# Performance work log

Measured on AMD Instinct MI355X. Metric: run time of the kernel, lower is better.

## Reference

```python
"""Two-layer hybrid streaming-encoder trunk with parallel head groups per layer.

Each layer: pre-RMSNorm -> ONE combined input projection whose columns are split
into a chunked-band relative-bias attention group (8 heads x 64, QK-norm) and a
chunked gMLP spatial-gating group (8 channel groups x 64) -> per-group output
RMSNorm -> concatenation -> ONE output projection -> residual; then pre-RMSNorm
SwiGLU FFN -> residual. All mixing is chunk-causal with CHUNK = 64 frames.

Inputs:  x (BATCH, SEQ, D_MODEL) float32 plus per-layer parameters stacked on a
         leading DEPTH axis.
Output:  (BATCH, SEQ, D_MODEL)
"""
import jax, jax.numpy as jnp
from jax import lax

D_MODEL = 1024
BATCH = 8
SEQ = 2048
DEPTH = 2

CHUNK = 64
MIX_WIDTH = D_MODEL
ATT_HEADS = 8
HEAD_DIM = 64
ATT_WIDTH = ATT_HEADS * HEAD_DIM
LEFT_CHUNKS = 8
BAND = (LEFT_CHUNKS + 1) * CHUNK
MAX_REL = 2 * CHUNK
GMLP_WIDTH = MIX_WIDTH - ATT_WIDTH
GMLP_GROUPS = 8
GMLP_GROUP_DIM = GMLP_WIDTH // GMLP_GROUPS
GMLP_BLOCK = 128
D_FF = ((8 * D_MODEL // 3 + 255) // 256) * 256
IN_WIDTH = 3 * ATT_WIDTH + 2 * GMLP_WIDTH
EPS = 1e-6
NEG_INF = -1e30


def rmsnorm(x, g):
    x32 = x.astype(jnp.float32)
    y = x32 * lax.rsqrt(jnp.mean(x32 * x32, axis=-1, keepdims=True) + EPS)
    return (y * g.astype(jnp.float32)).astype(x.dtype)


def band_attention(q, k, v, q_g, k_g, rel_table):
    """Chunked attention: each chunk of CHUNK queries attends to its own chunk and
    the LEFT_CHUNKS previous chunks. q,k,v: (B, S, ATT_WIDTH). rel_table: (H, 2*MAX_REL+1)."""
    B, S, _ = q.shape
    nc = S // CHUNK
    shp = (B, nc, CHUNK, ATT_HEADS, HEAD_DIM)
    q = rmsnorm(q.reshape(shp), q_g)
    k = rmsnorm(k.reshape(shp), k_g)
    v = v.reshape(shp)
    pad = ((0, 0), (LEFT_CHUNKS, 0), (0, 0), (0, 0), (0, 0))
    kp = jnp.pad(k, pad)
    vp = jnp.pad(v, pad)
    k_band = jnp.concatenate([kp[:, j:j + nc] for j in range(LEFT_CHUNKS + 1)], axis=2)
    v_band = jnp.concatenate([vp[:, j:j + nc] for j in range(LEFT_CHUNKS + 1)], axis=2)
    scores = jnp.einsum('bnqhd,bnkhd->bhnqk', q, k_band).astype(jnp.float32) * (HEAD_DIM ** -0.5)
    q_pos = LEFT_CHUNKS * CHUNK + jnp.arange(CHUNK)[:, None]
    k_pos = jnp.arange(BAND)[None, :]
    rel_idx = jnp.clip(q_pos - k_pos, -MAX_REL, MAX_REL) + MAX_REL
    bias = rel_table[:, rel_idx].astype(jnp.float32)
    scores = scores + bias[None, :, None, :, :]
    key_chunk = jnp.arange(nc)[:, None] - LEFT_CHUNKS + (jnp.arange(BAND) // CHUNK)[None, :]
    valid = key_chunk >= 0
    scores = jnp.where(valid[None, None, :, None, :], scores, NEG_INF)
    p = jax.nn.softmax(scores, axis=-1).astype(v.dtype)
    out = jnp.einsum('bhnqk,bnkhd->bnqhd', p, v_band)
    return out.reshape(B, S, ATT_WIDTH)


def spatial_gating(u, vg, norm_g, w_s, b_s):
    """gMLP spatial gating unit over blocks of GMLP_BLOCK positions, per channel group.
    u, vg: (B, S, GMLP_WIDTH); w_s: (G, T, T); b_s: (G, T)."""
    B, S, _ = u.shape
    nb = S // GMLP_BLOCK
    u = jax.nn.gelu(u)
    vg = rmsnorm(jax.nn.gelu(vg), norm_g)
    vg = vg.reshape(B, nb, GMLP_BLOCK, GMLP_GROUPS, GMLP_GROUP_DIM)
    t = jnp.arange(GMLP_BLOCK)
    mask = (t[:, None] // CHUNK) >= (t[None, :] // CHUNK)
    w = jnp.where(mask[None], w_s, jnp.zeros_like(w_s))
    mixed = jnp.einsum('gts,bnsgc->bntgc', w, vg) + b_s.T[None, None, :, :, None]
    return u * mixed.reshape(B, S, GMLP_WIDTH)


def setup_inputs(seed: int = 0) -> dict:
    key = jax.random.key(seed)
    ks = jax.random.split(key, 16)
    f32 = jnp.float32
    nrm = lambda k, shp, s: jax.random.normal(k, shp, f32) * s
    return {
        "x": nrm(ks[0], (BATCH, SEQ, D_MODEL), 1.0),
        "mix_norm_g": 1.0 + nrm(ks[1], (DEPTH, D_MODEL), 0.02),
        "w_in": nrm(ks[2], (DEPTH, D_MODEL, IN_WIDTH), D_MODEL ** -0.5),
        "q_norm_g": 1.0 + nrm(ks[3], (DEPTH, HEAD_DIM), 0.02),
        "k_norm_g": 1.0 + nrm(ks[4], (DEPTH, HEAD_DIM), 0.02),
        "rel_bias": nrm(ks[5], (DEPTH, ATT_HEADS, 2 * MAX_REL + 1), 0.1),
        "sgu_norm_g": 1.0 + nrm(ks[6], (DEPTH, GMLP_WIDTH), 0.02),
        "w_spatial": nrm(ks[7], (DEPTH, GMLP_GROUPS, GMLP_BLOCK, GMLP_BLOCK), 0.5 * GMLP_BLOCK ** -0.5),
        "b_spatial": 1.0 + nrm(ks[8], (DEPTH, GMLP_GROUPS, GMLP_BLOCK), 0.01),
        "att_out_norm_g": 1.0 + nrm(ks[9], (DEPTH, ATT_WIDTH), 0.02),
        "gmlp_out_norm_g": 1.0 + nrm(ks[10], (DEPTH, GMLP_WIDTH), 0.02),
        "w_out": nrm(ks[11], (DEPTH, MIX_WIDTH, D_MODEL), MIX_WIDTH ** -0.5),
        "ffn_norm_g": 1.0 + nrm(ks[12], (DEPTH, D_MODEL), 0.02),
        "w_ffn_in": nrm(ks[13], (DEPTH, D_MODEL, 2 * D_FF), D_MODEL ** -0.5),
        "w_ffn_out": nrm(ks[14], (DEPTH, D_FF, D_MODEL), D_FF ** -0.5),
    }


def reference(x, mix_norm_g, w_in, q_norm_g, k_norm_g, rel_bias, sgu_norm_g, w_spatial,
              b_spatial, att_out_norm_g, gmlp_out_norm_g, w_out, ffn_norm_g, w_ffn_in,
              w_ffn_out):
    split_pts = [ATT_WIDTH, 2 * ATT_WIDTH, 3 * ATT_WIDTH, 3 * ATT_WIDTH + GMLP_WIDTH]
    for l in range(DEPTH):
        h = rmsnorm(x, mix_norm_g[l])
        proj = jnp.einsum('bsd,de->bse', h, w_in[l])
        q, k, v, u, vg = jnp.split(proj, split_pts, axis=-1)
        a = band_attention(q, k, v, q_norm_g[l], k_norm_g[l], rel_bias[l])
        g = spatial_gating(u, vg, sgu_norm_g[l], w_spatial[l], b_spatial[l])
        mix = jnp.concatenate([rmsnorm(a, att_out_norm_g[l]),
                               rmsnorm(g, gmlp_out_norm_g[l])], axis=-1)
        x = x + jnp.einsum('bse,ed->bsd', mix, w_out[l])
        h = rmsnorm(x, ffn_norm_g[l])
        gate, up = jnp.split(jnp.einsum('bsd,df->bsf', h, w_ffn_in[l]), 2, axis=-1)
        x = x + jnp.einsum('bsf,fd->bsd', jax.nn.silu(gate) * up, w_ffn_out[l])
    return x
```

## Files before the change

### kernel.hip

```cpp
#include <hip/hip_runtime.h>
#include <hip/hip_cooperative_groups.h>
#include <cstdio>
#include <cstdint>
namespace cg = cooperative_groups;
namespace pg8 {
#define PG8_LAS __attribute__((address_space(3)))
typedef unsigned short bf16_t;
typedef short bf16x8 __attribute__((ext_vector_type(8)));
typedef float f32x4 __attribute__((ext_vector_type(4)));
typedef unsigned u32x4 __attribute__((ext_vector_type(4)));
constexpr int BM = 256, BK = 64, HALF = 128, HTB = HALF * BK * 2  , STAGE_BYTES = 8 * HTB, NXCD = 8, WGM = 8;

__host__ __device__ __forceinline__ int lds_byte(int r, int c) { const int st = (r >> 4) * 2 + (c >> 5), rr = r & 15, cc = c & 31, ob = rr * 64 + cc * 2; return st * 1024 + (ob ^ (((ob >> 9) & 1) << 5)); }
__host__ __device__ __forceinline__ void stage_rc(int b, int& R, int& C) { const int st = b / 1024, sb = b % 1024, swz = sb ^ (((sb >> 9) & 1) << 5); R = (st >> 1) * 16 + swz / 64; C = (st & 1) * 32 + (swz % 64) / 2; }
__host__ __device__ __forceinline__ int perm32(int rho) { const int n = rho >> 4, i = rho & 15; return 8 * (i >> 2) + 4 * n + (i & 3); }

struct Unit { int pm, pn; };
struct Gemm { const bf16_t* A; const bf16_t* Bt; int M, N, K; };

struct StaticOrder {
    int nM, nN, nwg, G, c;
    __host__ __device__ void init(int M, int N, int G_, int c_) { nM = M / BM; nN = N / BM; nwg = nM * nN; G = G_; c = c_; }
    __host__ __device__ bool next(int i, Unit& u) const {
        const long L = (long)i * G + c; if (L >= nwg) return false;
// ... 248 lines not shown
                for (int m = 0; m < 4; ++m)
#pragma unroll
                    for (int n = 0; n < 2; ++n) acc[a][b][m][n] = (f32x4){0.f, 0.f, 0.f, 0.f};
        }
        cur = nxt; cA = nA; cB = nB; ++ui;
        if constexpr (ALIGN_EPI) { if (wr == 1) PG8_BAR; }
    }
    PG8_WAIT_V(0);
    if constexpr (!ALIGN_EPI) { if (wr == 0) PG8_BAR; }
    PG8_BAR;
    if constexpr (Epi::AFTER_DRAIN) { E.fused(acc, cur, wr, wc, fr, fq, lds, wid, lane); S.done(cur); }
#undef PG8_SA
#undef PG8_SB
#undef PG8_STAGE
#undef PG8_LDA
#undef PG8_LDB
#undef PG8_MMA
#undef PG8_WAIT_V
#undef PG8_WAIT_L
#undef PG8_BAR
#undef PG8_SCHED
}
}
constexpr int NB = 8, SEQ = 2048, DM = 1024, M = NB * SEQ, NIN = 2560, DFF = 2816, NFF2 = 2 * DFF, DEPTH = 2;
constexpr int NWAVES = 8;
constexpr size_t MiB = 1u << 20;
constexpr size_t WS_ROWSS = 1 * MiB;
constexpr size_t WS_VGSS = 2 * MiB;
constexpr size_t WS_WSP = 3 * MiB;
constexpr size_t WS_W0 = 4 * MiB, WS_WSTRIDE = 24 * MiB;
constexpr size_t WOFF_IN = 0, WOFF_OUT = 5 * MiB, WOFF_FIN = 7 * MiB, WOFF_FOUT = 18 * MiB;
constexpr size_t WS_XB = 52 * MiB;
constexpr size_t WS_PROJ = 84 * MiB;
constexpr size_t WS_MIX = 164 * MiB;
constexpr size_t WS_HID = 84 * MiB;
constexpr size_t WS_END = 196 * MiB;
constexpr int LDS_BYTES = 147456;

#define GAS __attribute__((address_space(1)))
#define LAS __attribute__((address_space(3)))
typedef unsigned short bf16;
typedef unsigned v4u __attribute__((ext_vector_type(4)));
typedef float f32x4 __attribute__((ext_vector_type(4)));
__device__ __forceinline__ unsigned f2bf(float f) { unsigned u = __builtin_bit_cast(unsigned, f); return (u + 0x7fffu + ((u >> 16) & 1u)) >> 16; }
__device__ __forceinline__ unsigned pk2(float lo, float hi) { return f2bf(lo) | (f2bf(hi) << 16); }
__device__ __forceinline__ float bf2f(bf16 v) { return __builtin_bit_cast(float, (unsigned)v << 16); }
__device__ __forceinline__ float wave_sum(float v) {
#pragma unroll
    for (int o = 1; o < 64; o <<= 1) v += __shfl_xor(v, o);
    return v;
}
#define LDS_WAIT() asm volatile("s_waitcnt lgkmcnt(0)" ::: "memory")

typedef short tp_s16x4 __attribute__((ext_vector_type(4)));
__device__ __forceinline__ void p0_transpose_item(const float* W, int K, int N, bf16* WT, int k0, int n0, int prow0, int prow1, const float* gk, LAS unsigned char* scr, int lane) {
    const int lr = lane >> 4, n4 = (lane & 15) * 4;
    f32x4 v[16];
#pragma unroll
    for (int i = 0; i < 16; ++i) v[i] = *(const f32x4*)(W + (size_t)(k0 + 4 * i + lr) * N + n0 + n4);
#pragma unroll
    for (int i = 0; i < 16; ++i) { const int k = 4 * i + lr; const float gg = gk ? gk[k0 + k] : 1.f;
        unsigned long long w = (unsigned long long)pk2(v[i].x * gg, v[i].y * gg) | ((unsigned long long)pk2(v[i].z * gg, v[i].w * gg) << 32);
        *(LAS unsigned long long*)(scr + k * 128 + ((n4 * 2) ^ (((k >> 1) & 1) << 6))) = w; }
    asm volatile("" ::: "memory");
    const int hh = lane >> 5, g2 = (lane >> 4) & 1, i16 = lane & 15, qq = i16 >> 2, p4 = i16 & 3;
#pragma unroll
    for (int j = 0; j < 8; ++j) { const int c = 2 * (j >> 1) + hh, nb = 32 * (j & 1) + 16 * g2;
        const int a0 = (8 * c + qq) * 128 + (((nb + 4 * p4) * 2) ^ ((qq >> 1) << 6));
        const tp_s16x4 lo = __builtin_bit_cast(tp_s16x4, __builtin_amdgcn_ds_read_tr16_b64_v4i16((LAS tp_s16x4*)(scr + a0)));
        const tp_s16x4 hi4 = __builtin_bit_cast(tp_s16x4, __builtin_amdgcn_ds_read_tr16_b64_v4i16((LAS tp_s16x4*)(scr + a0 + 4 * 128)));
        typedef short s16x8_t __attribute__((ext_vector_type(8)));
        const s16x8_t o = (s16x8_t){lo[0], lo[1], lo[2], lo[3], hi4[0], hi4[1], hi4[2], hi4[3]};
        const int prow = ((j & 1) ? prow1 : prow0) + 16 * g2 + i16;
        *(s16x8_t*)(WT + (size_t)prow * K + k0 + 8 * c) = o; }
    LDS_WAIT(); asm volatile("" ::: "memory");
}
__host__ __device__ __forceinline__ int map_in(int n) { const int T = n >> 8, nn = n & 255; return 256 * T + 128 * ((nn >> 5) & 1) + 32 * (nn >> 6) + (nn & 31); }
__host__ __device__ __forceinline__ int map_fin(int n) { return n < DFF ? 256 * (n >> 7) + (n & 127) : 256 * ((n - DFF) >> 7) + 128 + ((n - DFF) & 127); }

typedef GAS unsigned gu32;
#define RLX_AGENT __ATOMIC_RELAXED, __HIP_MEMORY_SCOPE_AGENT
constexpr int MISC_OFF = LDS_BYTES - 64;
constexpr size_t WS_BAR = 0;
constexpr size_t BAR_ZERO_BYTES = 16384;
#define XB_TMO      128
#define XB_XCNT(j)  (256  + 64 * (j))
#define XB_XSUB(j)  (1280 + 64 * (j))
#define XB_XGEN(j)  (2304 + 64 * (j))
#define XB_TOP      3328
#define XB_TOPGEN   3392
#define XCD_BAR_WORDS 3456
#define XB_SPIN_CAP (1u << 18)

__device__ __forceinline__ unsigned xb_ld(unsigned* p)              { return __hip_atomic_load(p, __ATOMIC_RELAXED, __HIP_MEMORY_SCOPE_AGENT); }
__device__ __forceinline__ unsigned xb_add(unsigned* p, unsigned v) { return __hip_atomic_fetch_add(p, v, __ATOMIC_RELAXED, __HIP_MEMORY_SCOPE_AGENT); }
__device__ __forceinline__ unsigned xb_xcc_id() { return (unsigned)__builtin_amdgcn_s_getreg((3 << 11) | 20) & 0xFu; }
#define XB_SPIN(cond, bar) do { unsigned _sp = 0; while (cond) { __builtin_amdgcn_s_sleep(1); \
    if ((++_sp & 255u) == 0u) { if (xb_ld(&(bar)[XB_TMO])) break; if (_sp > XB_SPIN_CAP) { atomicAdd(&(bar)[XB_TMO], 1u); break; } } } } while (0)

struct XcdBarrier {
    unsigned* bar; unsigned x;
    volatile LAS unsigned* st;
};

__device__ __forceinline__ XcdBarrier xcd_barrier_post(unsigned* bar, volatile LAS unsigned* st) {
    XcdBarrier b; b.bar = bar; b.x = xb_xcc_id(); b.st = st;
    if (threadIdx.x == 0) (void)xb_add(&bar[XB_XCNT(b.x)], 1u);
    return b;
}
__device__ __forceinline__ void xcd_barrier_complete(unsigned* bar, unsigned x, unsigned& nloc, unsigned& nx) {
    const unsigned G = gridDim.x * gridDim.y * gridDim.z;
    unsigned sum, cnt, mine, sp = 0u;
    for (;;) {
        sum = 0u; cnt = 0u; mine = 0u;
#pragma unroll
        for (unsigned j = 0; j < 16; ++j) { const unsigned c = xb_ld(&bar[XB_XCNT(j)]); sum += c; cnt += (c > 0u) ? 1u : 0u; mine = (j == x) ? c : mine; }
        if (sum == G) break;
        __builtin_amdgcn_s_sleep(1);
        if ((++sp & 255u) == 0u) { if (xb_ld(&bar[XB_TMO])) break; if (sp > XB_SPIN_CAP) { atomicAdd(&bar[XB_TMO], 1u); break; } }
    }
    nloc = mine > 0u ? mine : 1u; nx = cnt > 0u ? cnt : 1u;
}

__device__ __forceinline__ void xcd_barrier(const XcdBarrier& b) {
    asm volatile("s_waitcnt vmcnt(0)" ::: "memory");
    __syncthreads();
    if (threadIdx.x == 0) {
        unsigned* bar = b.bar;
        __builtin_amdgcn_s_waitcnt(0);
        unsigned nloc = b.st[0], nx = b.st[1];
        if (nloc == 0u) { xcd_barrier_complete(bar, b.x, nloc, nx); b.st[0] = nloc; b.st[1] = nx; }
        const unsigned old = xb_add(&bar[XB_XSUB(b.x)], 1u);
        const unsigned gen = old / nloc;
        if (old + 1u == (gen + 1u) * nloc) {
            __builtin_amdgcn_fence(__ATOMIC_RELEASE, "agent");
            asm volatile("s_waitcnt vmcnt(0)" ::: "memory");
            const unsigned og = xb_add(&bar[XB_TOP], 1u);
            const unsigned tg = og / nx;
            if (og + 1u == (tg + 1u) * nx) xb_add(&bar[XB_TOPGEN], 1u);
            else XB_SPIN(xb_ld(&bar[XB_TOPGEN]) == tg, bar);
            __builtin_amdgcn_fence(__ATOMIC_ACQUIRE, "agent");
            xb_add(&bar[XB_XGEN(b.x)], 1u);
            asm volatile("s_waitcnt vmcnt(0)" ::: "memory");
        } else {
            XB_SPIN(xb_ld(&bar[XB_XGEN(b.x)]) == gen, bar);
            __builtin_amdgcn_fence(__ATOMIC_ACQUIRE, "agent");
            asm volatile("s_waitcnt vmcnt(0)" ::: "memory");
        }
    }
    __syncthreads();
}

#define GRID_BAR() do { XcdBarrier bar_; bar_.bar = (unsigned*)(kargs_ws() + WS_BAR); bar_.x = xb_xcc_id(); bar_.st = (volatile LAS unsigned*)(lds + MISC_OFF); xcd_barrier(bar_); } while (0)
struct Args { const float* in[15]; float* out; unsigned char* ws; };
typedef const __attribute__((address_space(4))) Args CArgs;
__device__ __forceinline__ CArgs* kargs();
__device__ __forceinline__ unsigned char* kargs_ws();
__device__ __forceinline__ CArgs* kargs() { CArgs* p = (CArgs*)__builtin_amdgcn_kernarg_segment_ptr(); asm volatile("" : "+s"(p)); return p; }
__device__ __forceinline__ unsigned char* kargs_ws() { return kargs()->ws; }

__device__ __forceinline__ void prologue(CArgs* a, LAS unsigned char* lds, int wave, int lane) {
    LAS unsigned char* scr = lds + wave * 16384;
    const int gw = blockIdx.x * NWAVES + wave, NGW = gridDim.x * NWAVES;
    constexpr int I_IN = (DM / 64) * (NIN / 64), I_OUT = (DM / 64) * (DM / 64), I_FIN = (DM / 64) * (NFF2 / 64), I_FOUT = (DFF / 64) * (DM / 64);
    constexpr int I_LAYER = I_IN + I_OUT + I_FIN + I_FOUT;
    for (int it = gw; it < DEPTH * I_LAYER; it += NGW) {
        const int l = it / I_LAYER; int r = it % I_LAYER;
        unsigned char* wb = a->ws + WS_W0 + (size_t)l * WS_WSTRIDE;
        if (r < I_IN) { const int nblk = NIN / 64, kb = r / nblk, nb = r % nblk;
            p0_transpose_item(a->in[2] + (size_t)l * DM * NIN, DM, NIN, (bf16*)(wb + WOFF_IN), 64 * kb, 64 * nb, map_in(64 * nb), map_in(64 * nb + 32), a->in[1] + l * DM, scr, lane); continue; } r -= I_IN;
        if (r < I_OUT) { const int nblk = DM / 64, kb = r / nblk, nb = r % nblk;
            p0_transpose_item(a->in[11] + (size_t)l * DM * DM, DM, DM, (bf16*)(wb + WOFF_OUT), 64 * kb, 64 * nb, 64 * nb, 64 * nb + 32, nullptr, scr, lane); continue; } r -= I_OUT;
        if (r < I_FIN) { const int nblk = NFF2 / 64, kb = r / nblk, nb = r % nblk;
            p0_transpose_item(a->in[13] + (size_t)l * DM * NFF2, DM, NFF2, (bf16*)(wb + WOFF_FIN), 64 * kb, 64 * nb, map_fin(64 * nb), map_fin(64 * nb + 32), a->in[12] + l * DM, scr, lane); continue; } r -= I_FIN;
        { const int nblk = DM / 64, kb = r / nblk, nb = r % nblk;
            p0_transpose_item(a->in[14] + (size_t)l * DFF * DM, DFF, DM, (bf16*)(wb + WOFF_FOUT), 64 * kb, 64 * nb, 64 * nb, 64 * nb + 32, nullptr, scr, lane); }
    }
    float* rowss = (float*)(a->ws + WS_ROWSS); bf16* xb = (bf16*)(a->ws + WS_XB);
    for (int m = gw; m < M; m += NGW) {
        const f32x4* xr = (const f32x4*)(a->in[0] + (size_t)m * DM) + lane;
        unsigned long long* o8 = (unsigned long long*)(xb + (size_t)m * DM) + lane;
        float s = 0.f;
#pragma unroll
        for (int j = 0; j < 4; ++j) { const f32x4 v = xr[64 * j]; s += (v.x * v.x + v.y * v.y) + (v.z * v.z + v.w * v.w);
            o8[64 * j] = (unsigned long long)pk2(v.x, v.y) | ((unsigned long long)pk2(v.z, v.w) << 32); }
        s = wave_sum(s);
        if (lane < 4) rowss[(size_t)m * 4 + lane] = lane == 0 ? s : 0.f;
    }
    { const float* wsp = a->in[7]; bf16* o = (bf16*)(a->ws + WS_WSP); const int gt = blockIdx.x * 512 + threadIdx.x, NT = gridDim.x * 512;
      for (int i = gt; i < DEPTH * 8 * 128 * 128; i += NT) { const int s = i & 127, t = (i >> 7) & 127; o[i] = (bf16)(((t >> 6) >= (s >> 6)) ? f2bf(wsp[i]) : 0u); } }
}

__device__ __forceinline__ void mixer_naive(CArgs* a, int l, LAS unsigned char* lds, int wave, int lane) {
    const bf16* P = (const bf16*)(a->ws + WS_PROJ); bf16* MIX = (bf16*)(a->ws + WS_MIX);
    const float* vgss = (const float*)(a->ws + WS_VGSS); const bf16* wsp = (const bf16*)(a->ws + WS_WSP) + (size_t)l * 8 * 128 * 128;
    const float* rel = a->in[5] + (size_t)l * 8 * 257; const float* sgu_g = a->in[6] + l * 512; const float* bsp = a->in[8] + l * 8 * 128;
    const float* ag = a->in[9] + l * 512; const float* gg = a->in[10] + l * 512;
    LAS float* red = (LAS float*)lds;
    for (int tok = blockIdx.x; tok < M; tok += gridDim.x) {
        const int b = tok / SEQ, t = tok % SEQ, c = t >> 6;
        const int h = wave;
        const float q = bf2f(P[(size_t)tok * NIN + h * 64 + lane]);
        float mx = -INFINITY, lsum = 0.f, o = 0.f;
        const int k0 = (c >= 8 ? c - 8 : 0) * 64, k1 = c * 64 + 63;
        for (int kt = k0; kt <= k1; ++kt) {
            const size_t kr = (size_t)(b * SEQ + kt) * NIN;
            float s = wave_sum(q * bf2f(P[kr + 512 + h * 64 + lane]));
            int d = t - kt; d = d < -128 ? -128 : (d > 128 ? 128 : d);
            s += rel[h * 257 + d + 128] * pg8::LOG2E;
            const float mn = fmaxf(mx, s), al = __builtin_amdgcn_exp2f(mx - mn), p = __builtin_amdgcn_exp2f(s - mn);
            lsum = lsum * al + p; o = o * al + p * bf2f(P[kr + 1024 + h * 64 + lane]); mx = mn;
        }
        o = o / lsum;
        const int g = wave, nb = t >> 7, tp = t & 127, ns = tp < 64 ? 64 : 128;
        float mixd = 0.f;
        for (int s = 0; s < ns; ++s) {
            const int srow = b * SEQ + nb * 128 + s;
            const f32x4* pv = (const f32x4*)(vgss + (size_t)srow * 8); const f32x4 p0 = pv[0], p1 = pv[1];
            const float rs = __builtin_amdgcn_rsqf((((p0[0] + p0[1]) + (p0[2] + p0[3])) + ((p1[0] + p1[1]) + (p1[2] + p1[3]))) * (1.0f / 512.0f) + pg8::RMS_EPS);
            mixd += bf2f(wsp[(g * 128 + tp) * 128 + s]) * (bf2f(P[(size_t)srow * NIN + 2048 + g * 64 + lane]) * rs * sgu_g[g * 64 + lane]);
        }
        const float gv = bf2f(P[(size_t)tok * NIN + 1536 + g * 64 + lane]) * (mixd + bsp[g * 128 + tp]);
        const float so = wave_sum(o * o), sg = wave_sum(gv * gv);
        __syncthreads();
        if (lane == 0) { red[wave] = so; red[8 + wave] = sg; }
        __syncthreads();
        float ta = 0.f, tg = 0.f;
#pragma unroll
        for (int w = 0; w < 8; ++w) { ta += red[w]; tg += red[8 + w]; }
        const float ra = __builtin_amdgcn_rsqf(ta * (1.0f / 512.0f) + pg8::RMS_EPS), rg = __builtin_amdgcn_rsqf(tg * (1.0f / 512.0f) + pg8::RMS_EPS);
        MIX[(size_t)tok * DM + h * 64 + lane] = (bf16)f2bf(o * ra * ag[h * 64 + lane]);
        MIX[(size_t)tok * DM + 512 + g * 64 + lane] = (bf16)f2bf(gv * rg * gg[g * 64 + lane]);
    }
    __syncthreads();
}

#ifndef FAST_MIXER
#define FAST_MIXER 1
#endif
#ifndef PHM
#define PHM 31
#endif
#ifndef REPM
#define REPM 0
#endif
#define REPEAT(bit) for (int rep_ = 0; rep_ < (((REPM) >> (bit)) & 1) + 1; ++rep_)
namespace mx {
typedef float f32x16 __attribute__((ext_vector_type(16)));
typedef short bf16x8 __attribute__((ext_vector_type(8)));
typedef short s16x4 __attribute__((ext_vector_type(4)));
typedef unsigned u32x2 __attribute__((ext_vector_type(2)));
constexpr int TBL_OFF = 131072;
constexpr int RS_OFF = TBL_OFF + 8 * 260 * 4 + 4096;
constexpr int RED_OFF = TBL_OFF + 8 * 260 * 4;
__device__ __forceinline__ int crow(int r, int hi) { return (r & 3) + 8 * (r >> 2) + 4 * hi; }
__device__ __forceinline__ int vimg(int row, int chunk) { return row * 128 + ((chunk * 16) ^ (((row >> 1) & 1) << 6)); }
__device__ __forceinline__ s16x4 tr64(LAS unsigned char* p) { return __builtin_bit_cast(s16x4, __builtin_amdgcn_ds_read_tr16_b64_v4i16((LAS s16x4*)p)); }
__device__ __forceinline__ bf16x8 cat8(s16x4 a, s16x4 b) { return (bf16x8){a[0], a[1], a[2], a[3], b[0], b[1], b[2], b[3]}; }
__device__ __forceinline__ unsigned cvtpk(float lo, float hi) { unsigned r; asm("v_cvt_pk_bf16_f32 %0, %1, %2" : "=v"(r) : "v"(lo), "v"(hi)); return r; }
#define MX_FENCE() asm volatile("" ::: "memory")

__device__ __forceinline__ void attn_task(const bf16* P, int b, int c, int h, LAS unsigned char* wl, const LAS float* tbl, int lane, f32x16 (&o)[2][2]) {
    const int r32 = lane & 31, hi = lane >> 5;
    const size_t tok0 = (size_t)b * SEQ + c * 64;
    bf16x8 qf[2][4];
#pragma unroll
    for (int qt = 0; qt < 2; ++qt)
#pragma unroll
        for (int d0 = 0; d0 < 4; ++d0) qf[qt][d0] = *(const bf16x8*)(P + (tok0 + 32 * qt + r32) * NIN + h * 64 + d0 * 16 + hi * 8);
#pragma unroll
    for (int r = 0; r < 16; ++r) { o[0][0][r] = 0.f; o[0][1][r] = 0.f; o[1][0][r] = 0.f; o[1][1][r] = 0.f; }
    float m[2] = {-INFINITY, -INFINITY}, l[2] = {0.f, 0.f};
    const int kc0 = c >= 8 ? c - 8 : 0;
    const int dhalf = (lane >> 4) & 1, qq = (lane & 15) >> 2, p4 = lane & 3;
    int vb[2];
#pragma unroll
    for (int dt = 0; dt < 2; ++dt) vb[dt] = 8192 + (4 * hi + qq) * 128 + ((64 * dt + 32 * dhalf + 8 * p4) ^ ((qq >> 1) << 6));
    const int prow = lane >> 3, pch = lane & 7;
    const unsigned voff = (unsigned)(prow * NIN + (pch ^ (((lane >> 4) & 1) << 2)) * 8) * 2u;
    const unsigned koff0 = (unsigned)(prow * NIN + (pch ^ (lane >> 4)) * 8) * 2u, koff1 = (unsigned)(prow * NIN + (pch ^ (lane >> 4) ^ 4) * 8) * 2u;
    const int swz = (r32 >> 1) & 7;
    int ka[4];
#pragma unroll
    for (int d0 = 0; d0 < 4; ++d0) ka[d0] = r32 * 128 + (((2 * d0 + hi) ^ swz) * 16);
#define MX_DMAK(kc) do { const char* kp_ = (const char*)(P + ((size_t)b * SEQ + (kc) * 64) * NIN + 512 + h * 64); \
        _Pragma("unroll") for (int i = 0; i < 8; ++i) __builtin_amdgcn_global_load_lds((const unsigned*)(kp_ + (size_t)(i * 8 * NIN) * 2 + ((i & 1) ? koff1 : koff0)), (LAS unsigned*)(wl + i * 1024), 16, 0, 0); } while (0)
#define MX_DMAV(kc) do { const char* vp_ = (const char*)(P + ((size_t)b * SEQ + (kc) * 64) * NIN + 1024 + h * 64); \
        _Pragma("unroll") for (int i = 0; i < 8; ++i) __builtin_amdgcn_global_load_lds((const unsigned*)(vp_ + (size_t)(i * 8 * NIN) * 2 + voff), (LAS unsigned*)(wl + 8192 + i * 1024), 16, 0, 0); } while (0)
    MX_DMAK(kc0);
    for (int kc = kc0; kc <= c; ++kc) {
        const int j = kc - c + 8;
        MX_DMAV(kc);
        asm volatile("s_waitcnt vmcnt(8)" ::: "memory");
        bf16x8 kf[2][4];
#pragma unroll
        for (int kt = 0; kt < 2; ++kt)
#pragma unroll
            for (int d0 = 0; d0 < 4; ++d0) kf[kt][d0] = *(const LAS bf16x8*)(wl + kt * 4096 + ka[d0]);
        asm volatile("s_waitcnt lgkmcnt(0)" ::: "memory");
        if (kc < c) MX_DMAK(kc + 1);
#pragma unroll
        for (int qt = 0; qt < 2; ++qt) {
            f32x16 st[2];
            if (j <= 5) { const float bc = tbl[256];
#pragma unroll
                for (int r = 0; r < 16; ++r) { st[0][r] = bc; st[1][r] = bc; } }
            else { int D0 = 64 * (8 - j) + 32 * qt + r32 - 4 * hi; asm volatile("" : "+v"(D0));
#pragma unroll
                for (int kt = 0; kt < 2; ++kt)
#pragma unroll
                    for (int r = 0; r < 16; ++r) { int idx = D0 - (32 * kt + (r & 3) + 8 * (r >> 2)); idx = idx < -128 ? -128 : (idx > 128 ? 128 : idx); st[kt][r] = tbl[idx + 128]; } }
#pragma unroll
            for (int kt = 0; kt < 2; ++kt)
#pragma unroll
                for (int d0 = 0; d0 < 4; ++d0) st[kt] = __builtin_amdgcn_mfma_f32_32x32x16_bf16(kf[kt][d0], qf[qt][d0], st[kt], 0, 0, 0);
            float mxv = fmaxf(st[0][0], st[1][0]);
#pragma unroll
            for (int r = 1; r < 16; ++r) mxv = fmaxf(mxv, fmaxf(st[0][r], st[1][r]));
            mxv = fmaxf(mxv, __shfl_xor(mxv, 32));
            const float mn = fmaxf(m[qt], mxv), al = __builtin_amdgcn_exp2f(m[qt] - mn); m[qt] = mn;
            float rs = 0.f;
#pragma unroll
            for (int kt = 0; kt < 2; ++kt)
#pragma unroll
                for (int r = 0; r < 16; ++r) { const float p = __builtin_amdgcn_exp2f(st[kt][r] - mn); st[kt][r] = p; rs += p; }
            l[qt] = l[qt] * al + rs;
#pragma unroll
            for (int r = 0; r < 16; ++r) { o[qt][0][r] *= al; o[qt][1][r] *= al; }
            bf16x8 pf[4];
#pragma unroll
            for (int s = 0; s < 4; ++s) { v4u w; const int kt = s >> 1, r0 = 8 * (s & 1);
                w.x = cvtpk(st[kt][r0 + 0], st[kt][r0 + 1]); w.y = cvtpk(st[kt][r0 + 2], st[kt][r0 + 3]); w.z = cvtpk(st[kt][r0 + 4], st[kt][r0 + 5]); w.w = cvtpk(st[kt][r0 + 6], st[kt][r0 + 7]);
                pf[s] = __builtin_bit_cast(bf16x8, w); }
            if (qt == 0) { if (kc < c) asm volatile("s_waitcnt vmcnt(8)" ::: "memory"); else asm volatile("s_waitcnt vmcnt(0)" ::: "memory"); }
#pragma unroll
            for (int dt = 0; dt < 2; ++dt) { s16x4 va[4], vc[4]; const unsigned vaddr = (unsigned)(uintptr_t)(wl + vb[dt]);
#pragma unroll
                for (int s = 0; s < 4; ++s) { asm volatile("ds_read_b64_tr_b16 %0, %1 offset:%c2" : "=&v"(va[s]) : "v"(vaddr), "i"(16 * s * 128) : "memory");
                                              asm volatile("ds_read_b64_tr_b16 %0, %1 offset:%c2" : "=&v"(vc[s]) : "v"(vaddr), "i"((16 * s + 8) * 128) : "memory"); }
                asm volatile("s_waitcnt lgkmcnt(0)" : "+v"(va[0]), "+v"(va[1]), "+v"(va[2]), "+v"(va[3]), "+v"(vc[0]), "+v"(vc[1]), "+v"(vc[2]), "+v"(vc[3]) :: "memory");
#pragma unroll
                for (int s = 0; s < 4; ++s) o[qt][dt] = __builtin_amdgcn_mfma_f32_32x32x16_bf16(cat8(va[s], vc[s]), pf[s], o[qt][dt], 0, 0, 0); }
        }
        MX_FENCE();
    }
#undef MX_DMAK
#undef MX_DMAV
#pragma unroll
    for (int qt = 0; qt < 2; ++qt) { float lt = l[qt]; lt += __shfl_xor(lt, 32); const float inv = 1.0f / lt;
#pragma unroll
        for (int r = 0; r < 16; ++r) { o[qt][0][r] *= inv; o[qt][1][r] *= inv; } }
}

__device__ __forceinline__ void sgu_task(const bf16* P, const LAS float* rstab, const bf16* wsp_l, const float* sgu_g, const float* bsp_l, int b, int c, int g, LAS unsigned char* wl, int lane_in, f32x16 (&o)[2][2]) {
    int lane = lane_in; asm volatile("" : "+v"(lane));
    const int r32 = lane & 31, hi = lane >> 5;
    const int nb = c >> 1, cb = c & 1, ns = cb ? 128 : 64;
    const size_t srow0 = (size_t)b * SEQ + nb * 128, tok0 = (size_t)b * SEQ + c * 64;
    const int prow = lane >> 3, pch = lane & 7;
    const f32x4 g0 = *(const f32x4*)(sgu_g + g * 64 + pch * 8), g1 = *(const f32x4*)(sgu_g + g * 64 + pch * 8 + 4);
    MX_FENCE();
#pragma unroll
    for (int hb = 0; hb < 2; ++hb) {
        if (hb * 64 < ns) {
            v4u raw[8];
#pragma unroll
            for (int i = 0; i < 8; ++i) raw[i] = *(const v4u*)(P + (srow0 + hb * 64 + prow + 8 * i) * NIN + 2048 + g * 64 + pch * 8);
#pragma unroll
            for (int i = 0; i < 8; ++i) { const int row = hb * 64 + prow + 8 * i; const float rs = rstab[row];
                v4u w;
                w.x = cvtpk(__builtin_bit_cast(float, raw[i].x << 16) * rs * g0[0], __builtin_bit_cast(float, raw[i].x & 0xffff0000u) * rs * g0[1]);
                w.y = cvtpk(__builtin_bit_cast(float, raw[i].y << 16) * rs * g0[2], __builtin_bit_cast(float, raw[i].y & 0xffff0000u) * rs * g0[3]);
                w.z = cvtpk(__builtin_bit_cast(float, raw[i].z << 16) * rs * g1[0], __builtin_bit_cast(float, raw[i].z & 0xffff0000u) * rs * g1[1]);
                w.w = cvtpk(__builtin_bit_cast(float, raw[i].w << 16) * rs * g1[2], __builtin_bit_cast(float, raw[i].w & 0xffff0000u) * rs * g1[3]);
                *(LAS v4u*)(wl + vimg(row, pch)) = w; }
        }
    }
    MX_FENCE();
#pragma unroll
    for (int r = 0; r < 16; ++r) { o[0][0][r] = 0.f; o[0][1][r] = 0.f; o[1][0][r] = 0.f; o[1][1][r] = 0.f; }
    const int dhalf = (lane >> 4) & 1, qq = (lane & 15) >> 2, p4 = lane & 3;
    int vbs[2];
#pragma unroll
    for (int ct = 0; ct < 2; ++ct) vbs[ct] = (8 * hi + qq) * 128 + ((64 * ct + 32 * dhalf + 8 * p4) ^ ((qq >> 1) << 6));
    const bf16* wrow = wsp_l + ((size_t)g * 128 + cb * 64 + r32) * 128 + hi * 8;
#pragma unroll 2
    for (int step = 0; step < ns / 16; ++step) {
        const bf16x8 wf0 = *(const bf16x8*)(wrow + 16 * step), wf1 = *(const bf16x8*)(wrow + 32 * 128 + 16 * step);
#pragma unroll
        for (int ct = 0; ct < 2; ++ct) { const s16x4 a0 = tr64(wl + vbs[ct] + (16 * step) * 128), a1 = tr64(wl + vbs[ct] + (16 * step + 4) * 128);
            const bf16x8 af = cat8(a0, a1);
            o[0][ct] = __builtin_amdgcn_mfma_f32_32x32x16_bf16(af, wf0, o[0][ct], 0, 0, 0);
            o[1][ct] = __builtin_amdgcn_mfma_f32_32x32x16_bf16(af, wf1, o[1][ct], 0, 0, 0); }
    }
    MX_FENCE();
#pragma unroll
    for (int tt = 0; tt < 2; ++tt) {
        const float bt = bsp_l[g * 128 + cb * 64 + 32 * tt + r32];
        const bf16* up = P + (tok0 + 32 * tt + r32) * NIN + 1536 + g * 64 + 4 * hi;
#pragma unroll
        for (int ct = 0; ct < 2; ++ct)
#pragma unroll
            for (int rg = 0; rg < 4; ++rg) { const u32x2 uu = *(const u32x2*)(up + 32 * ct + 8 * rg);
                o[tt][ct][4 * rg + 0] = __builtin_bit_cast(float, uu.x << 16) * (o[tt][ct][4 * rg + 0] + bt); o[tt][ct][4 * rg + 1] = __builtin_bit_cast(float, uu.x & 0xffff0000u) * (o[tt][ct][4 * rg + 1] + bt);
                o[tt][ct][4 * rg + 2] = __builtin_bit_cast(float, uu.y << 16) * (o[tt][ct][4 * rg + 2] + bt); o[tt][ct][4 * rg + 3] = __builtin_bit_cast(float, uu.y & 0xffff0000u) * (o[tt][ct][4 * rg + 3] + bt); }
    }
}

__device__ __forceinline__ void norm_store(const f32x16 (&o)[2][2], LAS float* red, int wave, int lane_in, const float* gain, bf16* dst) {
    int lane = lane_in; asm volatile("" : "+v"(lane));
    const int r32 = lane & 31, hi = lane >> 5;
#pragma unroll
    for (int tt = 0; tt < 2; ++tt) { float ss = 0.f;
#pragma unroll
        for (int r = 0; r < 16; ++r) ss += o[tt][0][r] * o[tt][0][r] + o[tt][1][r] * o[tt][1][r];
        ss += __shfl_xor(ss, 32);
        if (hi == 0) red[wave * 64 + tt * 32 + r32] = ss; }
    __syncthreads();
#pragma unroll
    for (int tt = 0; tt < 2; ++tt) { float tot = 0.f;
#pragma unroll
        for (int w = 0; w < 8; ++w) tot += red[w * 64 + tt * 32 + r32];
        const float rn = __builtin_amdgcn_rsqf(tot * (1.0f / 512.0f) + pg8::RMS_EPS);
#pragma unroll
        for (int ct = 0; ct < 2; ++ct)
#pragma unroll
            for (int rg = 0; rg < 4; ++rg) { const int ch = 32 * ct + 8 * rg + 4 * hi; const f32x4 gv = *(const f32x4*)(gain + ch);
                u32x2 w; w.x = cvtpk(o[tt][ct][4 * rg + 0] * rn * gv[0], o[tt][ct][4 * rg + 1] * rn * gv[1]); w.y = cvtpk(o[tt][ct][4 * rg + 2] * rn * gv[2], o[tt][ct][4 * rg + 3] * rn * gv[3]);
                *(u32x2*)(dst + (size_t)(32 * tt + r32) * DM + ch) = w; } }
}

__device__ __forceinline__ void mixer_fast(CArgs* a, int l, LAS unsigned char* lds, int wave, int lane) {
    const bf16* P = (const bf16*)(a->ws + WS_PROJ); bf16* MIX = (bf16*)(a->ws + WS_MIX);
    const float* vgss = (const float*)(a->ws + WS_VGSS); const bf16* wsp_l = (const bf16*)(a->ws + WS_WSP) + (size_t)l * 8 * 128 * 128;
    const float* rel = a->in[5] + (size_t)l * 8 * 257; const float* sgu_g = a->in[6] + l * 512; const float* bsp_l = a->in[8] + l * 8 * 128;
    const float* ag = a->in[9] + l * 512; const float* gg = a->in[10] + l * 512;
    LAS float* tbl = (LAS float*)(lds + TBL_OFF); LAS float* red = (LAS float*)(lds + RED_OFF); LAS float* rstab = (LAS float*)(lds + RS_OFF);
    for (int i = threadIdx.x; i < 8 * 257; i += NWAVES * 64) { const int h = i / 257, k = i % 257; tbl[h * 260 + k] = rel[i] * pg8::LOG2E; }
    __syncthreads();
    LAS unsigned char* wl = lds + wave * 16384;
    for (int u = blockIdx.x; u < NB * (SEQ / 64); u += gridDim.x) {
        const int b = u & 7, c = u >> 3;
        const size_t tok0 = (size_t)b * SEQ + c * 64;
        if (threadIdx.x < 128) {
            const size_t srow = (size_t)b * SEQ + (c >> 1) * 128 + threadIdx.x;
            const f32x4 p0 = *(const f32x4*)(vgss + srow * 8), p1 = *(const f32x4*)(vgss + srow * 8 + 4);
            rstab[threadIdx.x] = __builtin_amdgcn_rsqf((((p0[0] + p0[1]) + (p0[2] + p0[3])) + ((p1[0] + p1[1]) + (p1[2] + p1[3]))) * (1.0f / 512.0f) + pg8::RMS_EPS); }
        f32x16 o[2][2];
        REPEAT(7) attn_task(P, b, c, wave, wl, tbl + wave * 260, lane, o);
        norm_store(o, red, wave, lane, ag + wave * 64, MIX + tok0 * DM + wave * 64);
        REPEAT(8) sgu_task(P, rstab, wsp_l, sgu_g, bsp_l, b, c, wave, wl, lane, o);
        norm_store(o, red + 512, wave, lane, gg + wave * 64, MIX + tok0 * DM + 512 + wave * 64);
    }
    __syncthreads();
}
}

__global__ void __launch_bounds__(NWAVES * 64, 2) fwd_megakernel(Args a_unused) {
    extern __shared__ __attribute__((aligned(16))) unsigned char lds_raw[];
    LAS unsigned char* lds = (LAS unsigned char*)lds_raw;
    if (threadIdx.x < 16) ((LAS unsigned*)(lds + MISC_OFF))[threadIdx.x] = 0u;
    __syncthreads();
    (void)xcd_barrier_post((unsigned*)(kargs_ws() + WS_BAR), (volatile LAS unsigned*)(lds + MISC_OFF));
    { const int tid = threadIdx.x, lane = tid & 63, wave = __builtin_amdgcn_readfirstlane(tid >> 6);
      REPEAT(0) prologue(kargs(), lds, wave, lane); }
    GRID_BAR();
#if (REPM >> 6) & 1
    for (int i_ = 0; i_ < 10; ++i_) GRID_BAR();
#endif
#pragma nounroll
    for (int l = 0; l < DEPTH; ++l) {
#if PHM & 1
        REPEAT(1) {
            CArgs* a = kargs(); unsigned char* ws = a->ws; unsigned char* wb = ws + WS_W0 + (size_t)l * WS_WSTRIDE;
            pg8::Gemm g{(const bf16*)(ws + WS_XB), (const bf16*)(wb + WOFF_IN), M, NIN, DM}; pg8::StaticOrder S; S.init(M, NIN, (int)gridDim.x, (int)blockIdx.x);
            pg8::EpiInProj E{(bf16*)(ws + WS_PROJ), (const float*)(ws + WS_ROWSS), (float*)(ws + WS_VGSS), a->in[3] + l * 64, a->in[4] + l * 64};
            pg8::gemm_phase<pg8::EpiInProj, pg8::StaticOrder, true, true>(lds, g, S, E);
        }
#endif
        GRID_BAR();
#if PHM & 2
        REPEAT(2) { int tid = threadIdx.x; asm volatile("" : "+v"(tid)); const int lane = tid & 63, wave = __builtin_amdgcn_readfirstlane(tid >> 6);
#if FAST_MIXER
          mx::mixer_fast(kargs(), l, lds, wave, lane);
#else
          mixer_naive(kargs(), l, lds, wave, lane);
#endif
        }
#endif
        GRID_BAR();
#if PHM & 4
        REPEAT(3) {
            CArgs* a = kargs(); unsigned char* ws = a->ws; unsigned char* wb = ws + WS_W0 + (size_t)l * WS_WSTRIDE; float* xo = a->out;
            float* xw = (((REPM >> 3) & 1) && rep_ == 0) ? (float*)(ws + 84 * MiB) : xo;
            pg8::Gemm g{(const bf16*)(ws + WS_MIX), (const bf16*)(wb + WOFF_OUT), M, DM, DM}; pg8::StaticOrder S; S.init(M, DM, (int)gridDim.x, (int)blockIdx.x);
            pg8::EpiResid E{l == 0 ? a->in[0] : (const float*)xo, xw, (bf16*)(ws + WS_XB), (float*)(ws + WS_ROWSS), 1};
            pg8::gemm_phase<pg8::EpiResid, pg8::StaticOrder, false, true>(lds, g, S, E);
        }
#endif
        GRID_BAR();
#if PHM & 8
        REPEAT(4) {
            CArgs* a = kargs(); unsigned char* ws = a->ws; unsigned char* wb = ws + WS_W0 + (size_t)l * WS_WSTRIDE;
            pg8::Gemm g{(const bf16*)(ws + WS_XB), (const bf16*)(wb + WOFF_FIN), M, NFF2, DM}; pg8::StaticOrder S; S.init(M, NFF2, (int)gridDim.x, (int)blockIdx.x);
            pg8::EpiSwiGLU E{(bf16*)(ws + WS_HID), (const float*)(ws + WS_ROWSS)};
            pg8::gemm_phase<pg8::EpiSwiGLU, pg8::StaticOrder, true, true>(lds, g, S, E);
        }
#endif
        GRID_BAR();
#if PHM & 16
        REPEAT(5) {
            CArgs* a = kargs(); unsigned char* ws = a->ws; unsigned char* wb = ws + WS_W0 + (size_t)l * WS_WSTRIDE; float* xo = a->out;
            float* xw = (((REPM >> 5) & 1) && rep_ == 0) ? (float*)(ws + 192 * MiB) : xo;
            pg8::Gemm g{(const bf16*)(ws + WS_HID), (const bf16*)(wb + WOFF_FOUT), M, DM, DFF}; pg8::StaticOrder S; S.init(M, DM, (int)gridDim.x, (int)blockIdx.x);
            pg8::EpiResid E{xo, xw, (bf16*)(ws + WS_XB), (float*)(ws + WS_ROWSS), l + 1 < DEPTH ? 1 : 0};
            pg8::gemm_phase<pg8::EpiResid, pg8::StaticOrder, false, true>(lds, g, S, E);
        }
#endif
        if (l + 1 < DEPTH) GRID_BAR();
    }
}

extern "C" void kernel_launch(void* const* d_in, const int* in_sizes, int n_in, void* d_out, int out_size, void* d_ws, size_t ws_size, hipStream_t stream) {
    static int grid = 0;
    if (grid == 0) {
        if (n_in != 15 || in_sizes[0] != M * DM || out_size != M * DM || ws_size < WS_END) { fprintf(stderr, "kernel_launch: unexpected shapes (n_in %d, ws %zu)\n", n_in, ws_size); grid = -1; return; }
        int dev = 0, cus = 0, per_cu = 0;
        hipGetDevice(&dev); hipDeviceGetAttribute(&cus, hipDeviceAttributeMultiprocessorCount, dev);
        if (hipFuncSetAttribute((const void*)fwd_megakernel, hipFuncAttributeMaxDynamicSharedMemorySize, LDS_BYTES) != hipSuccess) { fprintf(stderr, "kernel_launch: hipFuncSetAttribute failed\n"); grid = -1; return; }
        if (hipOccupancyMaxActiveBlocksPerMultiprocessor(&per_cu, (const void*)fwd_megakernel, NWAVES * 64, LDS_BYTES) != hipSuccess || per_cu < 1) { fprintf(stderr, "kernel_launch: occupancy query failed (%d)\n", per_cu); (void)hipGetLastError(); per_cu = 1; }
        grid = cus * (per_cu > 1 ? 1 : per_cu);
        if (grid != 256) { fprintf(stderr, "kernel_launch: built for a 256-CU device (one 256x256 unit per workgroup in the N = 1024 phases); got %d\n", grid); grid = -1; return; }
    }
    if (grid < 0) return;
    if (hipMemsetAsync((char*)d_ws + WS_BAR, 0, BAR_ZERO_BYTES, stream) != hipSuccess) { fprintf(stderr, "kernel_launch: hipMemsetAsync failed\n"); return; }
    Args a{};
    for (int i = 0; i < 15; ++i) a.in[i] = (const float*)d_in[i];
    a.out = (float*)d_out; a.ws = (unsigned char*)d_ws;
    void* args[] = {&a};
    hipError_t e = hipLaunchCooperativeKernel((const void*)fwd_megakernel, dim3(grid), dim3(NWAVES * 64), args, LDS_BYTES, stream);
    if (e != hipSuccess) fprintf(stderr, "cooperative launch failed: %s (grid %d)\n", hipGetErrorString(e), grid);
}
```

Baseline: 1.023 ms.

## Use per-group barriers, defer layer-1 weight conversion, streamline attention softmax

Replaces most grid-wide barriers with group barriers over blocks sharing blockIdx mod 8. These skip the release fence when a group sits on a single XCD. Layer-1 weight conversion moves out of the prologue and into the second half of the grid after the first in-projection, overlapping it with other work. The attention softmax now uses a padded bias table without clamping, v_max3 reductions, and folds the constant bias into the max subtraction. Group barriers only stay correct if the static GEMM and mixer work assignment keeps data dependencies within a group. If it does not, this adds a risk of races.

```diff
diff --git a/kernel.hip b/kernel.hip
--- a/kernel.hip
+++ b/kernel.hip
@@ -354,7 +354,7 @@
 #define RLX_AGENT __ATOMIC_RELAXED, __HIP_MEMORY_SCOPE_AGENT
 constexpr int MISC_OFF = LDS_BYTES - 64;
 constexpr size_t WS_BAR = 0;
-constexpr size_t BAR_ZERO_BYTES = 16384;
+constexpr size_t BAR_ZERO_BYTES = 32768;
 #define XB_TMO      128
 #define XB_XCNT(j)  (256  + 64 * (j))
 #define XB_XSUB(j)  (1280 + 64 * (j))
@@ -423,6 +423,25 @@
     __syncthreads();
 }
 
+constexpr size_t WS_GCNT = 16384, WS_GMASK = 16384 + 8 * 256;
+__device__ __forceinline__ void group_barrier(unsigned char* ws, volatile LAS unsigned* misc) {
+    asm volatile("s_waitcnt vmcnt(0)" ::: "memory");
+    __syncthreads();
+    if (threadIdx.x == 0) {
+        unsigned bx = blockIdx.x; asm volatile("" : "+s"(bx));
+        unsigned* cnt = (unsigned*)(ws + WS_GCNT) + 64 * (bx & 7u);
+        const unsigned pure = misc[4], ep = misc[5] + 1u; misc[5] = ep;
+        if (!pure) { __builtin_amdgcn_fence(__ATOMIC_RELEASE, "agent"); asm volatile("s_waitcnt vmcnt(0)" ::: "memory"); }
+        (void)xb_add(cnt, 1u);
+        const unsigned target = ep * (gridDim.x >> 3);
+        unsigned sp = 0u;
+        while (xb_ld(cnt) < target) { __builtin_amdgcn_s_sleep(1); if (++sp > (1u << 22)) break; }
+        __builtin_amdgcn_fence(__ATOMIC_ACQUIRE, "agent");
+        asm volatile("s_waitcnt vmcnt(0)" ::: "memory");
+    }
+    __syncthreads();
+}
+#define GROUP_BAR() group_barrier(kargs_ws(), (volatile LAS unsigned*)(lds + MISC_OFF))
 #define GRID_BAR() do { XcdBarrier bar_; bar_.bar = (unsigned*)(kargs_ws() + WS_BAR); bar_.x = xb_xcc_id(); bar_.st = (volatile LAS unsigned*)(lds + MISC_OFF); xcd_barrier(bar_); } while (0)
 struct Args { const float* in[15]; float* out; unsigned char* ws; };
 typedef const __attribute__((address_space(4))) Args CArgs;
@@ -431,12 +450,12 @@
 __device__ __forceinline__ CArgs* kargs() { CArgs* p = (CArgs*)__builtin_amdgcn_kernarg_segment_ptr(); asm volatile("" : "+s"(p)); return p; }
 __device__ __forceinline__ unsigned char* kargs_ws() { return kargs()->ws; }
 
-__device__ __forceinline__ void prologue(CArgs* a, LAS unsigned char* lds, int wave, int lane) {
+__device__ __forceinline__ void convert_weights(CArgs* a, LAS unsigned char* lds, int wave, int lane, int l0, int l1, int gw, int NGW) {
     LAS unsigned char* scr = lds + wave * 16384;
-    const int gw = blockIdx.x * NWAVES + wave, NGW = gridDim.x * NWAVES;
     constexpr int I_IN = (DM / 64) * (NIN / 64), I_OUT = (DM / 64) * (DM / 64), I_FIN = (DM / 64) * (NFF2 / 64), I_FOUT = (DFF / 64) * (DM / 64);
     constexpr int I_LAYER = I_IN + I_OUT + I_FIN + I_FOUT;
-    for (int it = gw; it < DEPTH * I_LAYER; it += NGW) {
+#pragma nounroll
+    for (int it = l0 * I_LAYER + gw; it < l1 * I_LAYER; it += NGW) {
         const int l = it / I_LAYER; int r = it % I_LAYER;
         unsigned char* wb = a->ws + WS_W0 + (size_t)l * WS_WSTRIDE;
         if (r < I_IN) { const int nblk = NIN / 64, kb = r / nblk, nb = r % nblk;
@@ -448,6 +467,10 @@
         { const int nblk = DM / 64, kb = r / nblk, nb = r % nblk;
             p0_transpose_item(a->in[14] + (size_t)l * DFF * DM, DFF, DM, (bf16*)(wb + WOFF_FOUT), 64 * kb, 64 * nb, 64 * nb, 64 * nb + 32, nullptr, scr, lane); }
     }
+}
+__device__ __forceinline__ void prologue(CArgs* a, LAS unsigned char* lds, int wave, int lane) {
+    const int gw = blockIdx.x * NWAVES + wave, NGW = gridDim.x * NWAVES;
+    convert_weights(a, lds, wave, lane, 0, 1, gw, NGW);
     float* rowss = (float*)(a->ws + WS_ROWSS); bf16* xb = (bf16*)(a->ws + WS_XB);
     for (int m = gw; m < M; m += NGW) {
         const f32x4* xr = (const f32x4*)(a->in[0] + (size_t)m * DM) + lane;
@@ -523,14 +546,16 @@
 typedef short s16x4 __attribute__((ext_vector_type(4)));
 typedef unsigned u32x2 __attribute__((ext_vector_type(2)));
 constexpr int TBL_OFF = 131072;
-constexpr int RS_OFF = TBL_OFF + 8 * 260 * 4 + 4096;
-constexpr int RED_OFF = TBL_OFF + 8 * 260 * 4;
+constexpr int TBL_LD = 320;
+constexpr int RS_OFF = TBL_OFF + 8 * TBL_LD * 4 + 4096;
+constexpr int RED_OFF = TBL_OFF + 8 * TBL_LD * 4;
 __device__ __forceinline__ int crow(int r, int hi) { return (r & 3) + 8 * (r >> 2) + 4 * hi; }
 __device__ __forceinline__ int vimg(int row, int chunk) { return row * 128 + ((chunk * 16) ^ (((row >> 1) & 1) << 6)); }
 __device__ __forceinline__ s16x4 tr64(LAS unsigned char* p) { return __builtin_bit_cast(s16x4, __builtin_amdgcn_ds_read_tr16_b64_v4i16((LAS s16x4*)p)); }
 __device__ __forceinline__ bf16x8 cat8(s16x4 a, s16x4 b) { return (bf16x8){a[0], a[1], a[2], a[3], b[0], b[1], b[2], b[3]}; }
 __device__ __forceinline__ unsigned cvtpk(float lo, float hi) { unsigned r; asm("v_cvt_pk_bf16_f32 %0, %1, %2" : "=v"(r) : "v"(lo), "v"(hi)); return r; }
 #define MX_FENCE() asm volatile("" ::: "memory")
+__device__ __forceinline__ float max3f(float a, float b, float c) { float r; asm("v_max3_f32 %0, %1, %2, %3" : "=v"(r) : "v"(a), "v"(b), "v"(c)); return r; }
 
 __device__ __forceinline__ void attn_task(const bf16* P, int b, int c, int h, LAS unsigned char* wl, const LAS float* tbl, int lane, f32x16 (&o)[2][2]) {
     const int r32 = lane & 31, hi = lane >> 5;
@@ -574,28 +599,31 @@
 #pragma unroll
         for (int qt = 0; qt < 2; ++qt) {
             f32x16 st[2];
-            if (j <= 5) { const float bc = tbl[256];
-#pragma unroll
-                for (int r = 0; r < 16; ++r) { st[0][r] = bc; st[1][r] = bc; } }
-            else { int D0 = 64 * (8 - j) + 32 * qt + r32 - 4 * hi; asm volatile("" : "+v"(D0));
+            float badd = 0.f;
+            if (j <= 5) { badd = tbl[256];
+#pragma unroll
+                for (int r = 0; r < 16; ++r) { st[0][r] = 0.f; st[1][r] = 0.f; } }
+            else { const LAS float* tb = tbl + (64 * (8 - j) + 32 * qt + r32 - 4 * hi + 128 - 63);
 #pragma unroll
                 for (int kt = 0; kt < 2; ++kt)
 #pragma unroll
-                    for (int r = 0; r < 16; ++r) { int idx = D0 - (32 * kt + (r & 3) + 8 * (r >> 2)); idx = idx < -128 ? -128 : (idx > 128 ? 128 : idx); st[kt][r] = tbl[idx + 128]; } }
+                    for (int r = 0; r < 16; ++r) st[kt][r] = tb[63 - (32 * kt + (r & 3) + 8 * (r >> 2))]; }
 #pragma unroll
             for (int kt = 0; kt < 2; ++kt)
 #pragma unroll
                 for (int d0 = 0; d0 < 4; ++d0) st[kt] = __builtin_amdgcn_mfma_f32_32x32x16_bf16(kf[kt][d0], qf[qt][d0], st[kt], 0, 0, 0);
-            float mxv = fmaxf(st[0][0], st[1][0]);
-#pragma unroll
-            for (int r = 1; r < 16; ++r) mxv = fmaxf(mxv, fmaxf(st[0][r], st[1][r]));
-            mxv = fmaxf(mxv, __shfl_xor(mxv, 32));
-            const float mn = fmaxf(m[qt], mxv), al = __builtin_amdgcn_exp2f(m[qt] - mn); m[qt] = mn;
+            asm volatile("s_nop 15\n\ts_nop 7" : "+v"(st[0]), "+v"(st[1]));
+            float mxa = max3f(st[0][0], st[0][1], st[0][2]), mxb = max3f(st[1][0], st[1][1], st[1][2]);
+#pragma unroll
+            for (int r = 3; r < 15; r += 2) { mxa = max3f(mxa, st[0][r], st[0][r + 1]); mxb = max3f(mxb, st[1][r], st[1][r + 1]); }
+            float mxv = max3f(mxa, mxb, st[0][15]); mxv = max3f(mxv, st[1][15], mxv);
+            mxv = max3f(mxv, __shfl_xor(mxv, 32), mxv) + badd;
+            const float mn = max3f(m[qt], mxv, mxv), al = __builtin_amdgcn_exp2f(m[qt] - mn), sub = mn - badd; m[qt] = mn;
             float rs = 0.f;
 #pragma unroll
             for (int kt = 0; kt < 2; ++kt)
 #pragma unroll
-                for (int r = 0; r < 16; ++r) { const float p = __builtin_amdgcn_exp2f(st[kt][r] - mn); st[kt][r] = p; rs += p; }
+                for (int r = 0; r < 16; ++r) { const float p = __builtin_amdgcn_exp2f(st[kt][r] - sub); st[kt][r] = p; rs += p; }
             l[qt] = l[qt] * al + rs;
 #pragma unroll
             for (int r = 0; r < 16; ++r) { o[qt][0][r] *= al; o[qt][1][r] *= al; }
@@ -708,7 +736,7 @@
     const float* rel = a->in[5] + (size_t)l * 8 * 257; const float* sgu_g = a->in[6] + l * 512; const float* bsp_l = a->in[8] + l * 8 * 128;
     const float* ag = a->in[9] + l * 512; const float* gg = a->in[10] + l * 512;
     LAS float* tbl = (LAS float*)(lds + TBL_OFF); LAS float* red = (LAS float*)(lds + RED_OFF); LAS float* rstab = (LAS float*)(lds + RS_OFF);
-    for (int i = threadIdx.x; i < 8 * 257; i += NWAVES * 64) { const int h = i / 257, k = i % 257; tbl[h * 260 + k] = rel[i] * pg8::LOG2E; }
+    for (int i = threadIdx.x; i < 8 * TBL_LD; i += NWAVES * 64) { const int h = i / TBL_LD, k = i % TBL_LD; tbl[i] = rel[h * 257 + (k < 256 ? k : 256)] * pg8::LOG2E; }
     __syncthreads();
     LAS unsigned char* wl = lds + wave * 16384;
     for (int u = blockIdx.x; u < NB * (SEQ / 64); u += gridDim.x) {
@@ -719,7 +747,7 @@
             const f32x4 p0 = *(const f32x4*)(vgss + srow * 8), p1 = *(const f32x4*)(vgss + srow * 8 + 4);
             rstab[threadIdx.x] = __builtin_amdgcn_rsqf((((p0[0] + p0[1]) + (p0[2] + p0[3])) + ((p1[0] + p1[1]) + (p1[2] + p1[3]))) * (1.0f / 512.0f) + pg8::RMS_EPS); }
         f32x16 o[2][2];
-        REPEAT(7) attn_task(P, b, c, wave, wl, tbl + wave * 260, lane, o);
+        REPEAT(7) attn_task(P, b, c, wave, wl, tbl + wave * TBL_LD, lane, o);
         norm_store(o, red, wave, lane, ag + wave * 64, MIX + tok0 * DM + wave * 64);
         REPEAT(8) sgu_task(P, rstab, wsp_l, sgu_g, bsp_l, b, c, wave, wl, lane, o);
         norm_store(o, red + 512, wave, lane, gg + wave * 64, MIX + tok0 * DM + 512 + wave * 64);
@@ -735,8 +763,10 @@
     __syncthreads();
     (void)xcd_barrier_post((unsigned*)(kargs_ws() + WS_BAR), (volatile LAS unsigned*)(lds + MISC_OFF));
     { const int tid = threadIdx.x, lane = tid & 63, wave = __builtin_amdgcn_readfirstlane(tid >> 6);
-      REPEAT(0) prologue(kargs(), lds, wave, lane); }
+      REPEAT(0) prologue(kargs(), lds, wave, lane);
+      if (tid == 0) __hip_atomic_fetch_or((unsigned*)(kargs_ws() + WS_GMASK) + 64 * (blockIdx.x & 7), 1u << xb_xcc_id(), __ATOMIC_RELAXED, __HIP_MEMORY_SCOPE_AGENT); }
     GRID_BAR();
+    if (threadIdx.x == 0) { const unsigned mk = xb_ld((unsigned*)(kargs_ws() + WS_GMASK) + 64 * (blockIdx.x & 7)); ((volatile LAS unsigned*)(lds + MISC_OFF))[4] = (__builtin_popcount(mk) == 1) ? 1u : 0u; }
 #if (REPM >> 6) & 1
     for (int i_ = 0; i_ < 10; ++i_) GRID_BAR();
 #endif
@@ -750,7 +780,12 @@
             pg8::gemm_phase<pg8::EpiInProj, pg8::StaticOrder, true, true>(lds, g, S, E);
         }
 #endif
-        GRID_BAR();
+        if (l == 0 && 2 * blockIdx.x >= gridDim.x) {
+            int tid = threadIdx.x; asm volatile("" : "+v"(tid)); const int lane = tid & 63, wave = __builtin_amdgcn_readfirstlane(tid >> 6);
+            const int half = gridDim.x - gridDim.x / 2;
+            convert_weights(kargs(), lds, wave, lane, 1, 2, (blockIdx.x - gridDim.x / 2) * NWAVES + wave, half * NWAVES);
+        }
+        GROUP_BAR();
 #if PHM & 2
         REPEAT(2) { int tid = threadIdx.x; asm volatile("" : "+v"(tid)); const int lane = tid & 63, wave = __builtin_amdgcn_readfirstlane(tid >> 6);
 #if FAST_MIXER
@@ -760,7 +795,7 @@
 #endif
         }
 #endif
-        GRID_BAR();
+        GROUP_BAR();
 #if PHM & 4
         REPEAT(3) {
             CArgs* a = kargs(); unsigned char* ws = a->ws; unsigned char* wb = ws + WS_W0 + (size_t)l * WS_WSTRIDE; float* xo = a->out;
@@ -770,7 +805,7 @@
             pg8::gemm_phase<pg8::EpiResid, pg8::StaticOrder, false, true>(lds, g, S, E);
         }
 #endif
-        GRID_BAR();
+        GROUP_BAR();
 #if PHM & 8
         REPEAT(4) {
             CArgs* a = kargs(); unsigned char* ws = a->ws; unsigned char* wb = ws + WS_W0 + (size_t)l * WS_WSTRIDE;
@@ -779,7 +814,7 @@
             pg8::gemm_phase<pg8::EpiSwiGLU, pg8::StaticOrder, true, true>(lds, g, S, E);
         }
 #endif
-        GRID_BAR();
+        GROUP_BAR();
 #if PHM & 16
         REPEAT(5) {
             CArgs* a = kargs(); unsigned char* ws = a->ws; unsigned char* wb = ws + WS_W0 + (size_t)l * WS_WSTRIDE; float* xo = a->out;
```

After: 997.3 us. 2.5% less time.
